# Performance work log

Measured on AMD Instinct MI355X. Metric: run time of the kernel, lower is better.

## Reference

```python
import math
import jax, jax.numpy as jnp
from jax import lax

D_MODEL = 1024
BATCH = 16
SEQ = 4096
DEPTH = 2
DEC_BATCH = 32
DEC_SEQ = 16
PAST_LEN = 1024

CHUNK = 64
D_MIX = 2 * D_MODEL
HEAD_DIM = 64
D_A = 3 * D_MIX // 8
H_A = D_A // HEAD_DIM
R_W = 64
R_A = 64
GN_EPS = 64e-5
D_B = 3 * D_MIX // 8
H_B = D_B // HEAD_DIM
N_GROUPS = 2
HPG = H_B // N_GROUPS
D_STATE = 128
CONV_W = 4
CONV_DIM = D_B + 2 * N_GROUPS * D_STATE
D_C = D_MIX - D_A - D_B
H_C = D_C // HEAD_DIM
SB_BLOCK = 128
W_SHIFT = 3 * D_A + R_W + R_A
O1 = W_SHIFT
O2 = O1 + D_A
O3 = O2 + D_B
O4 = O3 + CONV_DIM
O5 = O4 + H_B
O6 = O5 + D_C
O7 = O6 + D_C
O8 = O7 + D_C
N_IN = O8 + D_C
IN_SPLITS = (O1, O2, O3, O4, O5, O6, O7, O8)


def rms_norm(x, w, eps=1e-6):
    xf = x.astype(jnp.float32)
    y = xf * lax.rsqrt(jnp.mean(xf * xf, axis=-1, keepdims=True) + eps)
    return (y * w.astype(jnp.float32)).astype(x.dtype)


def token_shift(u, prev, mu):
    u_prev = jnp.concatenate([prev.astype(u.dtype), u[:, :-1]], axis=1)
    return u + (u_prev - u) * mu, u[:, -1:]


def rwkv7_branch(ua, gate, S0, shift0, p):
    B, T, _ = ua.shape
    f32 = jnp.float32
    us, new_shift = token_shift(ua, shift0, p['rwkv_mu'])
    r, k, v, w_lo, a_lo = jnp.split(us, [D_A, 2 * D_A, 3 * D_A, 3 * D_A + R_W], axis=-1)
    w_log = -jax.nn.softplus(-(p['rwkv_w0'] + jnp.tanh(w_lo) @ p['rwkv_w2']).astype(f32)) - 0.5
    decay = jnp.exp(-jnp.exp(w_log))
    a = jax.nn.sigmoid((p['rwkv_a0'] + a_lo @ p['rwkv_a2']).astype(f32))
    heads = lambda t: t.astype(f32).reshape(B, T, H_A, HEAD_DIM)
    r, k, v, decay, a = heads(r), heads(k), heads(v), heads(decay), heads(a)
    kk = k * p['rwkv_k_k'].astype(f32).reshape(H_A, HEAD_DIM)
    kk = kk / jnp.maximum(jnp.sqrt(jnp.sum(kk * kk, axis=-1, keepdims=True)), 1e-12)
    k = k * (1.0 + (a - 1.0) * p['rwkv_k_a'].astype(f32).reshape(H_A, HEAD_DIM))

    def step(S, inp):
        r_t, w_t, k_t, v_t, rm_t, ad_t = inp
        sa = jnp.einsum('bhij,bhj->bhi', S, rm_t)
        S = S * w_t[:, :, None, :] + sa[..., None] * ad_t[:, :, None, :] + v_t[..., None] * k_t[:, :, None, :]
        return S, jnp.einsum('bhij,bhj->bhi', S, r_t)

    seq = tuple(t.swapaxes(0, 1) for t in (r, decay, k, v, -kk, kk * a))
    S_T, y = lax.scan(step, S0.astype(f32), seq)
    y = y.swapaxes(0, 1)
    mean = jnp.mean(y, axis=-1, keepdims=True)
    var = jnp.mean(jnp.square(y - mean), axis=-1, keepdims=True)
    y = (y - mean) * lax.rsqrt(var + GN_EPS) * p['rwkv_ln_w'].astype(f32).reshape(H_A, HEAD_DIM) \
        + p['rwkv_ln_b'].astype(f32).reshape(H_A, HEAD_DIM)
    y = y + jnp.sum(r * k * p['rwkv_r_k'].astype(f32), axis=-1, keepdims=True) * v
    out = y.reshape(B, T, D_A) * jax.nn.silu(gate.astype(f32))
    return out.astype(ua.dtype), S_T.astype(S0.dtype), new_shift.astype(shift0.dtype)


def ssd_chunked(x, dt, A, Bm, Cm, S0):
    Bsz, T = x.shape[:2]
    Q = math.gcd(T, CHUNK)
    nC = T // Q
    ch = lambda t: t.reshape(Bsz, nC, Q, *t.shape[2:])
    x, dt, Bm, Cm = ch(x), ch(dt), ch(Bm), ch(Cm)
    xdt = x * dt[..., None]
    a_cs = jnp.cumsum(dt * A, axis=2).transpose(0, 1, 3, 4, 2)
    tril = jnp.tril(jnp.ones((Q, Q), dtype=bool))
    seg = jnp.exp(jnp.where(tril, a_cs[..., :, None] - a_cs[..., None, :], -jnp.inf))
    scores = jnp.einsum('bcqgn,bcsgn->bcgqs', Cm, Bm)[:, :, :, None] * seg
    y_diag = jnp.einsum('bcgmqs,bcsgmp->bcqgmp', scores, xdt)
    decay_to_end = jnp.exp(a_cs[..., -1:] - a_cs)
    chunk_states = jnp.einsum('bcsgn,bcgms,bcsgmp->bcgmpn', Bm, decay_to_end, xdt)
    chunk_decay = jnp.exp(a_cs[..., -1])

    def step(S, inp):
        st, dec = inp
        return S * dec[..., None, None] + st, S

    S_T, S_in = lax.scan(step, S0, (chunk_states.swapaxes(0, 1), chunk_decay.swapaxes(0, 1)))
    S_in = S_in.swapaxes(0, 1)
    y_off = jnp.einsum('bcqgn,bcgmpn,bcgmq->bcqgmp', Cm, S_in, jnp.exp(a_cs))
    return (y_diag + y_off).reshape(Bsz, T, *x.shape[3:]), S_T


def mamba2_branch(z, xbc, dt_raw, S0, conv0, p):
    B, T, _ = xbc.shape
    f32 = jnp.float32
    xpad = jnp.concatenate([conv0.astype(xbc.dtype), xbc], axis=1)
    new_conv = xpad[:, T:]
    cw = p['ssm_conv_w'].astype(f32)
    conv = sum((xpad[:, i:i + T].astype(f32) * cw[i] for i in range(CONV_W)), start=p['ssm_conv_b'].astype(f32))
    xbc = jax.nn.silu(conv)
    xs, Bm, Cm = jnp.split(xbc, [D_B, D_B + N_GROUPS * D_STATE], axis=-1)
    xs = xs.reshape(B, T, N_GROUPS, HPG, HEAD_DIM)
    Bm = Bm.reshape(B, T, N_GROUPS, D_STATE)
    Cm = Cm.reshape(B, T, N_GROUPS, D_STATE)
    dt = jax.nn.softplus(dt_raw.astype(f32) + p['ssm_dt_bias'].astype(f32)).reshape(B, T, N_GROUPS, HPG)
    A = -jnp.exp(p['ssm_A_log'].astype(f32)).reshape(N_GROUPS, HPG)
    S0g = S0.astype(f32).reshape(B, N_GROUPS, HPG, HEAD_DIM, D_STATE)
    y, S_T = ssd_chunked(xs, dt, A, Bm, Cm, S0g)
    y = y + p['ssm_D'].astype(f32).reshape(N_GROUPS, HPG, 1) * xs
    y = y.reshape(B, T, D_B) * jax.nn.silu(z.astype(f32))
    y = rms_norm(y.reshape(B, T, N_GROUPS, D_B // N_GROUPS),
                 p['ssm_norm_w'].reshape(N_GROUPS, D_B // N_GROUPS), 1e-5).reshape(B, T, D_B)
    return y.astype(z.dtype), S_T.reshape(B, H_B, HEAD_DIM, D_STATE).astype(S0.dtype), new_conv.astype(conv0.dtype)


def stick_breaking_block(q, k, v, q_start):
    f32 = jnp.float32
    z = jnp.einsum('bhqd,bhkd->bhqk', q.astype(f32), k.astype(f32)) * (HEAD_DIM ** -0.5)
    q_pos = q_start + jnp.arange(q.shape[2])
    k_pos = jnp.arange(k.shape[2])
    causal = k_pos[None, :] < q_pos[:, None]
    log_keep = jnp.where(causal, jax.nn.log_sigmoid(-z), 0.0)
    log_tail = lax.cumsum(log_keep, axis=3, reverse=True) - log_keep
    att = jnp.where(causal, jnp.exp(jax.nn.log_sigmoid(z) + log_tail), 0.0)
    return jnp.einsum('bhqk,bhkd->bhqd', att, v.astype(f32))


def stick_breaking_branch(q, k, v, gate, k_cache, v_cache, p):
    B, T, _ = q.shape
    heads = lambda t: t.reshape(B, T, H_C, HEAD_DIM).transpose(0, 2, 1, 3)
    q = rms_norm(heads(q), p['sb_q_norm_w'])
    k = rms_norm(heads(k), p['sb_k_norm_w'])
    v = heads(v)
    P = k_cache.shape[2]
    k_all = jnp.concatenate([k_cache.astype(k.dtype), k], axis=2)
    v_all = jnp.concatenate([v_cache.astype(v.dtype), v], axis=2)
    outs = []
    for start in range(0, T, SB_BLOCK):
        end = min(T, start + SB_BLOCK)
        outs.append(stick_breaking_block(q[:, :, start:end], k_all[:, :, :P + end], v_all[:, :, :P + end], P + start))
    o = jnp.concatenate(outs, axis=2).transpose(0, 2, 1, 3).reshape(B, T, D_C)
    o = o * jax.nn.silu(gate.astype(jnp.float32))
    return o.astype(gate.dtype), k, v


def hybrid_layer(x, p, S_rwkv, shift, S_ssm, conv_buf, k_cache, v_cache):
    h = rms_norm(x, p['norm_w'])
    u = h @ p['w_in']
    ua, ga, zb, xbc, dtb, qc, kc, vc, gc = jnp.split(u, IN_SPLITS, axis=-1)
    oa, S_rwkv, shift = rwkv7_branch(ua, ga, S_rwkv, shift, p)
    ob, S_ssm, conv_buf = mamba2_branch(zb, xbc, dtb, S_ssm, conv_buf, p)
    oc, k_new, v_new = stick_breaking_branch(qc, kc, vc, gc, k_cache, v_cache, p)
    y = x + (jnp.concatenate([oa, ob, oc], axis=-1) @ p['w_out']).astype(x.dtype)
    return y, (S_rwkv, shift, S_ssm, conv_buf, k_new, v_new)


def setup_inputs(seed: int = 0) -> dict:
    key = jax.random.key(seed)
    ks = iter(jax.random.split(key, 40))
    f32 = jnp.float32
    nrm = lambda shape, s: s * jax.random.normal(next(ks), shape, f32)
    uni = lambda shape, lo, hi: jax.random.uniform(next(ks), shape, f32, minval=lo, maxval=hi)
    x_prompt = nrm((BATCH, SEQ, D_MODEL), 1.0)
    x_sample = nrm((DEC_BATCH, DEC_SEQ, D_MODEL), 1.0)
    state_rwkv = nrm((DEPTH, DEC_BATCH, H_A, HEAD_DIM, HEAD_DIM), 0.5)
    state_rwkv_shift = nrm((DEPTH, DEC_BATCH, 1, W_SHIFT), 1.0)
    state_ssm = nrm((DEPTH, DEC_BATCH, H_B, HEAD_DIM, D_STATE), 0.1)
    state_conv = nrm((DEPTH, DEC_BATCH, CONV_W - 1, CONV_DIM), 1.0)
    cache_sb_k = nrm((DEPTH, DEC_BATCH, H_C, PAST_LEN, HEAD_DIM), 1.0)
    cache_sb_v = nrm((DEPTH, DEC_BATCH, H_C, PAST_LEN, HEAD_DIM), 1.0)
    norm_w = 1.0 + nrm((DEPTH, D_MODEL), 0.02)
    w_in = nrm((DEPTH, D_MODEL, N_IN), D_MODEL ** -0.5)
    w_out = nrm((DEPTH, D_MIX, D_MODEL), 0.5 * D_MIX ** -0.5)
    rwkv_mu = uni((DEPTH, W_SHIFT), 0.0, 1.0)
    rwkv_w0 = uni((DEPTH, D_A), -4.0, 1.0)
    rwkv_w2 = nrm((DEPTH, R_W, D_A), 0.5 * R_W ** -0.5)
    rwkv_a0 = nrm((DEPTH, D_A), 0.5)
    rwkv_a2 = nrm((DEPTH, R_A, D_A), 0.5 * R_A ** -0.5)
    rwkv_k_k = 0.85 + nrm((DEPTH, D_A), 0.02)
    rwkv_k_a = 1.0 + nrm((DEPTH, D_A), 0.02)
    rwkv_r_k = nrm((DEPTH, H_A, HEAD_DIM), 0.1)
    rwkv_ln_w = 1.0 + nrm((DEPTH, D_A), 0.02)
    rwkv_ln_b = nrm((DEPTH, D_A), 0.02)
    ssm_conv_w = nrm((DEPTH, CONV_W, CONV_DIM), CONV_W ** -0.5)
    ssm_conv_b = nrm((DEPTH, CONV_DIM), 0.02)
    dt0 = jnp.exp(uni((DEPTH, H_B), math.log(1e-3), math.log(1e-1)))
    ssm_dt_bias = dt0 + jnp.log(-jnp.expm1(-dt0))
    ssm_A_log = jnp.log(uni((DEPTH, H_B), 1.0, 16.0))
    ssm_D = 1.0 + nrm((DEPTH, H_B), 0.1)
    ssm_norm_w = 1.0 + nrm((DEPTH, D_B), 0.02)
    sb_q_norm_w = 1.0 + nrm((DEPTH, HEAD_DIM), 0.02)
    sb_k_norm_w = 1.0 + nrm((DEPTH, HEAD_DIM), 0.02)
    return {'x_prompt': x_prompt, 'x_sample': x_sample,
            'state_rwkv': state_rwkv, 'state_rwkv_shift': state_rwkv_shift,
# ... rest of the reference not shown
```

## Files before the change

kernel.hip:

```cpp
#include <hip/hip_runtime.h>
#include <hip/hip_cooperative_groups.h>
#include <cstdio>
namespace cg = cooperative_groups;

typedef unsigned short u16;
typedef __attribute__((ext_vector_type(8))) short bf16x8;
typedef __attribute__((ext_vector_type(4))) float f32x4;
typedef __attribute__((ext_vector_type(4))) unsigned u32x4;
typedef __attribute__((ext_vector_type(2))) unsigned u32x2;
#define DI __device__ __forceinline__

constexpr int DM = 1024, NB = 16, SEQ = 4096, NSB = 32, SSEQ = 16, PAST = 1024;
constexpr int MP = NB * SEQ, MS = NSB * SSEQ, MT = MP + MS;
constexpr int DA = 768, HA = 12, DB = 768, HB = 12, HPG = 6, DS = 128, CD = 1280, DC = 512, HC = 8;
constexpr int WSH = 2432;
constexpr int O1 = 2432, O2 = 3200, O3 = 3968, O4 = 5248, O5 = 5260, O6 = 5772, O7 = 6284, O8 = 6796, NIN = 7308;
constexpr int NP = 7424, NU = 6400;
constexpr int cGA = 0, cZB = 768, cGC = 1536, cUA = 2048, cXBC = 4480, cQ = 5760, cDT = 6272, cK = 6400, cV = 6912;
constexpr long oYP = 0;
constexpr long oYS = oYP + (long)MP * DM;
constexpr long oPRW = oYS + (long)MS * DM;
constexpr long oPSH = oPRW + 2L * NB * HA * 64 * 64;
constexpr long oPSS = oPSH + 2L * NB * WSH;
constexpr long oPCV = oPSS + 2L * NB * HB * 64 * DS;
constexpr long oPK = oPCV + 2L * NB * 3 * CD;
constexpr long oPV = oPK + 2L * NB * HC * SEQ * 64;
constexpr long oSRW = oPV + 2L * NB * HC * SEQ * 64;
constexpr long oSSH = oSRW + 2L * NSB * HA * 64 * 64;
constexpr long oSSS = oSSH + 2L * NSB * WSH;
constexpr long oSCV = oSSS + 2L * NSB * HB * 64 * DS;
constexpr long oSK = oSCV + 2L * NSB * 3 * CD;
constexpr long oSV = oSK + 2L * NSB * HC * SSEQ * 64;
constexpr size_t wsWIN = 0;
constexpr size_t wsWOUT = wsWIN + 2ull * NP * 1024 * 2;
constexpr size_t wsXN = wsWOUT + 2ull * 1024 * 2048 * 2;
constexpr size_t wsU = wsXN + (size_t)MT * 1024 * 2;
constexpr size_t wsSSQ = wsU + (size_t)MT * NU * 2;
constexpr size_t wsCNT = wsSSQ + (size_t)MT * 2 * 4;
constexpr size_t wsEND = wsCNT + 256;

constexpr int PW_N = 19;
__device__ __constant__ int pw_idx[PW_N] = {8,11,12,13,14,15,16,17,18,19,20,21,22,23,24,25,26,27,28};
__device__ __constant__ int pw_size[PW_N] = {2048,4864,1536,98304,1536,98304,1536,1536,1536,1536,1536,10240,2560,24,24,24,1536,128,128};
__device__ __constant__ int pw_off[PW_N] = {0,2048,6912,8448,106752,108288,206592,208128,209664,211200,212736,214272,224512,227072,227136,227200,227264,228800,228928};
constexpr size_t wsPW = wsEND;
constexpr size_t wsEND2 = wsPW + 229056ull * 4;
#define PW(p, k) ((const float*)((p).ws + wsPW) + PWOFF_##k)
#define PWOFF_8 0
#define PWOFF_11 2048
#define PWOFF_12 6912
#define PWOFF_13 8448
#define PWOFF_14 106752
#define PWOFF_15 108288
#define PWOFF_16 206592
#define PWOFF_17 208128
#define PWOFF_18 209664
#define PWOFF_19 211200
#define PWOFF_20 212736
#define PWOFF_21 214272
#define PWOFF_22 224512
#define PWOFF_23 227072
#define PWOFF_24 227136
#define PWOFF_25 227200
#define PWOFF_26 227264
#define PWOFF_27 228800
#define PWOFF_28 228928

struct Params {
  const float* in[29];
  float* out;
  char* ws;
};

typedef __attribute__((ext_vector_type(2))) float f32x2_t;
typedef __attribute__((ext_vector_type(2))) __bf16 bf16x2_t;
DI u16 f2bf(float x) { return __builtin_bit_cast(u16, (__bf16)x); }
DI float bf2f(u16 v) { return __uint_as_float(((unsigned)v) << 16); }
DI unsigned pack2(float a, float b) { f32x2_t v = {a, b}; return __builtin_bit_cast(unsigned, __builtin_convertvector(v, bf16x2_t)); }
template <int CTRL> DI float dppf(float x) { return __int_as_float(__builtin_amdgcn_update_dpp(0, __float_as_int(x), CTRL, 0xF, 0xF, true)); }
template <int PAT> DI float swzf(float x) { return __int_as_float(__builtin_amdgcn_ds_swizzle(__float_as_int(x), PAT)); }
DI float bperm(float x, int srclane) { return __int_as_float(__builtin_amdgcn_ds_bpermute(srclane << 2, __float_as_int(x))); }
DI float sx1(float x) { return dppf<0xB1>(x); }
DI float sx2(float x) { return dppf<0x4E>(x); }
DI float sx4(float x) { return swzf<0x101F>(x); }
DI float sx8(float x) { return swzf<0x201F>(x); }
DI float sx16(float x) { return swzf<0x401F>(x); }
DI float red16(float v) { v += dppf<0x128>(v); v += dppf<0x124>(v); v += dppf<0x122>(v); v += dppf<0x121>(v); return v; }
DI float wave_sum(float v, int lane) {
  v = red16(v); v += sx16(v); v += bperm(v, lane ^ 32);
  return v;
}
DI float frcp(float x) { return __builtin_amdgcn_rcpf(x); }
DI float silu(float x) { return x * frcp(1.f + __expf(-x)); }
DI float softplusf(float x) { return fmaxf(x, 0.f) + __logf(1.f + __expf(-fabsf(x))); }
DI float dpp_xor1(float x) { return __int_as_float(__builtin_amdgcn_update_dpp(0, __float_as_int(x), 0xB1, 0xF, 0xF, true)); }
DI float dpp_xor2(float x) { return __int_as_float(__builtin_amdgcn_update_dpp(0, __float_as_int(x), 0x4E, 0xF, 0xF, true)); }
DI bf16x8 ldfrag(const u16* base, int ld, int row, int k) {
  return *(const bf16x8*)(base + row * ld + k);
}
// ... 27 lines not shown
  const int otid = opaque_tid(wv);
  for (int a = 0; a < PW_N; ++a) {
    const float* src = p.in[pw_idx[a]];
    float* dst = (float*)(p.ws + wsPW) + pw_off[a];
    for (int i = blockIdx.x * 256 + otid; i < pw_size[a]; i += gridDim.x * 256) dst[i] = src[i];
  }
  float* T = (float*)smc;
  const int tid = otid;
  const int nWin = (NP / 64) * 16, nWout = 32 * 16;
  const int total = 2 * (nWin + nWout);
  for (int t = blockIdx.x; t < total; t += gridDim.x) {
    int layer = t / (nWin + nWout), r = t % (nWin + nWout);
    __syncthreads();
    if (r < nWin) {
      int n0 = (r / 16) * 64, k0 = (r % 16) * 64;
      const float* W = p.in[9] + (size_t)layer * DM * NIN;
      const float* nw = p.in[8] + layer * DM;
      int nn = tid & 63, sc = src_col(n0 + nn);
      for (int kk = tid >> 6; kk < 64; kk += 4)
        T[kk * 65 + nn] = sc >= 0 ? W[(size_t)(k0 + kk) * NIN + sc] * nw[k0 + kk] : 0.f;
      __syncthreads();
      u16* D = (u16*)(p.ws + wsWIN) + (size_t)layer * NP * 1024;
      int kk = tid & 63;
      for (int n2 = tid >> 6; n2 < 64; n2 += 4) D[(size_t)(n0 + n2) * 1024 + k0 + kk] = f2bf(T[kk * 65 + n2]);
    } else {
      r -= nWin;
      int k0 = (r / 16) * 64, n0 = (r % 16) * 64;
      const float* W = p.in[10] + (size_t)layer * 2048 * 1024;
      const float* snw = p.in[26] + layer * DB;
      int nn = tid & 63;
      for (int kk = tid >> 6; kk < 64; kk += 4) {
        int k = k0 + kk;
        float s = (k >= 768 && k < 1536) ? snw[k - 768] : 1.f;
        T[kk * 65 + nn] = W[(size_t)k * 1024 + n0 + nn] * s;
      }
      __syncthreads();
      u16* D = (u16*)(p.ws + wsWOUT) + (size_t)layer * 1024 * 2048;
      int kk = tid & 63;
      for (int n2 = tid >> 6; n2 < 64; n2 += 4) D[(size_t)(n0 + n2) * 2048 + k0 + kk] = f2bf(T[kk * 65 + n2]);
    }
  }
}

DI void phase_norm(int wv, const Params& p, int layer) {
  const int otid = opaque_tid(wv);
  const int wave = otid >> 6, lane = otid & 63;
  u16* XN = (u16*)(p.ws + wsXN);
  for (long row = blockIdx.x * 4 + wave; row < MT; row += gridDim.x * 4) {
    const float4* x = (const float4*)xrow(p, layer, row);
    float4 v[4];
    float ss = 0.f;
#pragma unroll
    for (int i = 0; i < 4; ++i) {
      { const f32x4 t4 = __builtin_nontemporal_load((const f32x4*)x + lane + 64 * i); v[i] = float4{t4[0], t4[1], t4[2], t4[3]}; }
      ss += v[i].x * v[i].x + v[i].y * v[i].y + v[i].z * v[i].z + v[i].w * v[i].w;
    }
    ss = wave_sum(ss, lane);
    float rs = rsqrtf(ss * (1.f / 1024.f) + 1e-6f);
    u32x2* o = (u32x2*)(XN + row * 1024);
#pragma unroll
    for (int i = 0; i < 4; ++i) {
      u32x2 w;
      w[0] = pack2(v[i].x * rs, v[i].y * rs);
      w[1] = pack2(v[i].z * rs, v[i].w * rs);
      o[lane + 64 * i] = w;
    }
  }
  float* ssq = (float*)(p.ws + wsSSQ);
  for (long i = (long)blockIdx.x * 256 + otid; i < (long)MT * 2; i += (long)gridDim.x * 256) ssq[i] = 0.f;
  if (blockIdx.x == 0 && otid == 0) { ((int*)(p.ws + wsCNT))[layer] = 0; ((int*)(p.ws + wsCNT))[layer + 2] = 0; }
}

DI int swz(int row, int c) { return row * 128 + ((c ^ ((row >> 1) & 7)) << 4); }

DI void gemm_mainloop(int wv, const u16* __restrict__ A, long lda, long a_kstep, const u16* __restrict__ Bt, long ldb, int K,
                      char* smc, f32x4 (&acc)[4][4], const bool seg = false, const float* sc0 = nullptr, const float* sc1 = nullptr) {
  const int otid = opaque_tid(wv);
  const int tid = otid, lane = tid & 63, wave = tid >> 6, wm = wave >> 1, wn = wave & 1;
  char* As = smc;
  char* Bs = smc + 32768;
#pragma unroll
  for (int i = 0; i < 4; ++i)
#pragma unroll
    for (int j = 0; j < 4; ++j) acc[i][j] = f32x4{0.f, 0.f, 0.f, 0.f};
  u32x4 ra[4], rb[4], ra2[4], rb2[4];
  const int lr = tid >> 3, lc = tid & 7;
  const u16* ag = A + (long)lr * lda + lc * 8;
  const u16* bg = Bt + (long)lr * ldb + lc * 8;
  const int nk = K / 64;
#pragma unroll
  for (int i = 0; i < 4; ++i) {
    ra[i] = *(const u32x4*)(ag + (long)(32 * i) * lda);
    rb[i] = *(const u32x4*)(bg + (long)(32 * i) * ldb);
  }
#pragma unroll
  for (int i = 0; i < 4; ++i) {
    ra2[i] = *(const u32x4*)(ag + (long)(32 * i) * lda + a_kstep);
    rb2[i] = *(const u32x4*)(bg + (long)(32 * i) * ldb + 64);
  }
  __syncthreads();
#pragma unroll
  for (int i = 0; i < 4; ++i) {
    *(u32x4*)(As + swz(lr + 32 * i, lc)) = ra[i];
    *(u32x4*)(Bs + swz(lr + 32 * i, lc)) = rb[i];
  }
  __syncthreads();
  const int fr = lane & 15, fq = lane >> 4;
#define GEMM_STEP(kt, cur, fa, fb, wa, wb)                                                                       \
  {                                                                                                              \
    {     \
      const int kf = min((kt) + 2, nk - 1);                                                                      \
      _Pragma("unroll") for (int i = 0; i < 4; ++i) {                                                            \
        fa[i] = *(const u32x4*)(ag + (long)(32 * i) * lda + (long)kf * a_kstep);                                 \
        fb[i] = *(const u32x4*)(bg + (long)(32 * i) * ldb + kf * 64);                                            \
      }                                                                                                          \
    }                                                                                                            \
    const char* as = As + (cur) * 16384;                                                                         \
    const char* bs = Bs + (cur) * 16384;                                                                         \
    _Pragma("unroll") for (int ks = 0; ks < 2; ++ks) {                                                           \
      bf16x8 af[4], bfr[4];                                                                                      \
      _Pragma("unroll") for (int i = 0; i < 4; ++i) {                                                            \
        af[i] = *(const bf16x8*)(as + swz(wm * 64 + i * 16 + fr, ks * 4 + fq));                                  \
        bfr[i] = *(const bf16x8*)(bs + swz(wn * 64 + i * 16 + fr, ks * 4 + fq));                                 \
// ... 56 lines not shown
#pragma unroll
      for (int n = 0; n < 4; ++n)
#pragma unroll
        for (int jj = 0; jj < 4; ++jj) nwr[n][jj] = nw[n * 16 + 4 * fq + jj] * sc;
#pragma unroll
      for (int i = 0; i < 4; ++i) {
        float ss = 0.f;
#pragma unroll
        for (int n = 0; n < 4; ++n)
#pragma unroll
          for (int jj = 0; jj < 4; ++jj) ss += acc[i][n][jj] * acc[i][n][jj];
        ss += sx16(ss);
        ss += bperm(ss, lane ^ 32);
        const float rs = rsqrtf(ss * (1.f / 64.f) + 1e-6f);
#pragma unroll
        for (int n = 0; n < 4; ++n)
#pragma unroll
          for (int jj = 0; jj < 4; ++jj) acc[i][n][jj] *= rs * nwr[n][jj];
      }
    }
    if (colbase < NU) {
      u16* blk = U + (size_t)(colbase >> 6) * MT * 64 + ((size_t)tm * 128 + wm * 64) * 64;
      u16* R = (u16*)smc + wave * (64 * 72);
#pragma unroll
      for (int i = 0; i < 4; ++i)
#pragma unroll
        for (int n = 0; n < 4; ++n) {
          u32x2 pk;
          pk[0] = pack2(acc[i][n][0], acc[i][n][1]);
          pk[1] = pack2(acc[i][n][2], acc[i][n][3]);
          *(u32x2*)(R + (i * 16 + fr) * 72 + n * 16 + 4 * fq) = pk;
        }
#pragma unroll
      for (int k = 0; k < 8; ++k) {
        const int id = lane + 64 * k, r = id >> 3, c = id & 7;
        __builtin_nontemporal_store(*(const u32x4*)(R + r * 72 + c * 8), (u32x4*)(blk + r * 64 + c * 8));
      }
    } else {
      const bool kk = colbase < cV;
      const int head = (colbase - (kk ? cK : cV)) >> 6;
#pragma unroll
      for (int i = 0; i < 4; ++i) {
        const long row = (long)tm * 128 + wm * 64 + i * 16 + fr;
        float* dst;
        if (row < MP) {
          long b = row >> 12, tt = row & 4095;
          dst = p.out + (kk ? oPK : oPV) + ((((long)layer * NB + b) * HC + head) * SEQ + tt) * 64;
        } else {
          long r2 = row - MP, b = r2 >> 4, tt = r2 & 15;
          dst = p.out + (kk ? oSK : oSV) + ((((long)layer * NSB + b) * HC + head) * SSEQ + tt) * 64;
        }
#pragma unroll
        for (int n = 0; n < 4; ++n)
          __builtin_nontemporal_store(acc[i][n], (f32x4*)(dst + n * 16 + 4 * fq));
      }
    }
  }
}

DI void phase_outproj(int wv, const Params& p, int layer, char* smc) {
  const int otid = opaque_tid(wv);
  const u16* U = (const u16*)(p.ws + wsU);
  const u16* W = (const u16*)(p.ws + wsWOUT) + (size_t)layer * 1024 * 2048;
  const int lane = otid & 63, wave = otid >> 6, wm = wave >> 1, wn = wave & 1;
  const int fr = lane & 15, fq = lane >> 4;
  const int NTN = 8, NTM = MT / 128;
  const int xcd = blockIdx.x & 7, slot = blockIdx.x >> 3, nslots = gridDim.x >> 3;
  const int nmt = (NTM - xcd + 7) >> 3;
  for (int tl = slot; tl < nmt * NTN; tl += nslots) {
    const int tn = tl % NTN, tm = (tl / NTN) * 8 + xcd;
    f32x4 acc[4][4];
    float sc0[4], sc1[4];
    {
      const float* SSQ = (const float*)(p.ws + wsSSQ);
#pragma unroll
      for (int i = 0; i < 4; ++i) {
        const long row = (long)tm * 128 + wm * 64 + i * 16 + fr;
        sc0[i] = rsqrtf(SSQ[row * 2 + 0] * (1.f / 384.f) + 1e-5f);
        sc1[i] = rsqrtf(SSQ[row * 2 + 1] * (1.f / 384.f) + 1e-5f);
      }
    }
    gemm_mainloop(wv, U + (size_t)tm * 128 * 64, 64, (long)MT * 64, W + (size_t)tn * 128 * 2048, 2048, 2048, smc, acc, true, sc0, sc1);
#pragma unroll
    for (int i = 0; i < 4; ++i) {
      const long row = (long)tm * 128 + wm * 64 + i * 16 + fr;
      const float* xi = xrow(p, layer, row);
      float* yo = p.out + row * DM;
#pragma unroll
      for (int n = 0; n < 4; ++n) {
        const int col = tn * 128 + wn * 64 + n * 16 + 4 * fq;
        const f32x4 x4 = __builtin_nontemporal_load((const f32x4*)(xi + col));
        __builtin_nontemporal_store(x4 + acc[i][n], (f32x4*)(yo + col));
      }
    }
  }
}

DI void rwkv_item(int wv, const Params& p, int layer, int b, int h, bool samp, char* smc, bool dry) {
  const int otid = opaque_tid(wv);
  const int tid = otid, lane = tid & 63, w = tid >> 6, fr = lane & 15, fq = lane >> 4;
  const int lt = tid >> 4, lp = tid & 15;
  const int T = samp ? SSEQ : SEQ;
  const long row0 = samp ? (long)MP + b * SSEQ : (long)b * SEQ;
  u16* U = (u16*)(p.ws + wsU);
  float* CL = (float*)smc;
  float* AabF = CL + 2048;
  float* PC = AabF + 512;
// ... 18 lines not shown
  const float* shift0 = p.in[3] + ((size_t)layer * NSB + b) * WSH;
  const int hc = layer * DA + h * 64;
  int oc[5];
  float muc[5][4];
#pragma unroll
  for (int seg = 0; seg < 5; ++seg) {
    oc[seg] = (seg < 3 ? seg * 768 + h * 64 : (seg == 3 ? 2304 : 2368)) + 4 * lp;
#pragma unroll
    for (int e = 0; e < 4; ++e) muc[seg][e] = mu[oc[seg] + e];
  }
  float kkc[4], kac[4], rkc[4], lnw[4], lnb[4];
#pragma unroll
  for (int e = 0; e < 4; ++e) {
    kkc[e] = PW(p, 16)[hc + 4 * lp + e];
    kac[e] = PW(p, 17)[hc + 4 * lp + e];
    rkc[e] = PW(p, 18)[hc + 4 * lp + e];
    lnw[e] = PW(p, 19)[hc + 4 * lp + e];
    lnb[e] = PW(p, 20)[hc + 4 * lp + e];
  }
  const float w0c = PW(p, 12)[hc + 16 * w + fr], a0c = PW(p, 14)[hc + 16 * w + fr];
  bf16x8 bw[2], ba[2];
#pragma unroll
  for (int ks = 0; ks < 2; ++ks)
#pragma unroll
    for (int e = 0; e < 8; ++e) {
      const int j = 32 * ks + 8 * fq + e;
      bw[ks][e] = (short)f2bf(w2[(size_t)j * DA + 16 * w + fr]);
      ba[ks][e] = (short)f2bf(a2[(size_t)j * DA + 16 * w + fr]);
    }
  f32x4 Sacc[4];
  __syncthreads();
  {
    const float* s0 = p.in[2] + (((size_t)layer * NSB + b) * HA + h) * 4096;
#pragma unroll
    for (int nt = 0; nt < 4; ++nt)
#pragma unroll
      for (int jj = 0; jj < 4; ++jj) {
        const int i = 16 * w + 4 * fq + jj, j = 16 * nt + fr;
        float v = samp ? s0[i * 64 + j] : 0.f;
        Sacc[nt][jj] = v;
        Sb[i * 72 + j] = f2bf(v);
      }
    for (int id = tid; id < (2 * 64 * 40 + 64) / 2; id += 256) ((unsigned*)VT)[id] = 0u;
    for (int id = tid; id < (3 * 2 * 16 * 40) / 2; id += 256) ((unsigned*)Aak)[id] = 0u;
  }
  u32x2 cu[2][5], pu[2][5], gq[2];
  auto issue_loads = [&](int t0) {
#pragma unroll
    for (int u = 0; u < 2; ++u) {
      const int tt = min(t0 + lt + 16 * u, T - 1);
      const long row = row0 + tt;
#pragma unroll
      for (int seg = 0; seg < 5; ++seg) {
        cu[u][seg] = __builtin_nontemporal_load((const u32x2*)(U + uidx(row, cUA + oc[seg])));
        pu[u][seg] = *(const u32x2*)(U + uidx(tt > 0 ? row - 1 : row, cUA + oc[seg]));
      }
      gq[u] = __builtin_nontemporal_load((const u32x2*)(U + uidx(row, cGA + h * 64 + 4 * lp)));
    }
  };
  issue_loads(0);
  for (int t0 = 0; t0 < T; t0 += 32) {
    int fr_l = fr, fq_l = fq, lt_l = lt, lp_l = lp, w_l = w;
    asm volatile("" : "+v"(fr_l), "+v"(fq_l), "+v"(lt_l), "+v"(lp_l), "+v"(w_l));
    const int fr = fr_l, fq = fq_l, lt = lt_l, lp = lp_l, w = w_l;
    const int nsub = (T - t0) >= 32 ? 2 : 1;
    float rkv[2][3][4];
#pragma unroll
    for (int u = 0; u < 2; ++u) {
      const int tok = lt + 16 * u;
#pragma unroll
      for (int seg = 0; seg < 5; ++seg) {
        float c[4], pv[4], o[4];
        c[0] = __uint_as_float(cu[u][seg][0] << 16); c[1] = __uint_as_float(cu[u][seg][0] & 0xffff0000u);
        c[2] = __uint_as_float(cu[u][seg][1] << 16); c[3] = __uint_as_float(cu[u][seg][1] & 0xffff0000u);
        pv[0] = __uint_as_float(pu[u][seg][0] << 16); pv[1] = __uint_as_float(pu[u][seg][0] & 0xffff0000u);
        pv[2] = __uint_as_float(pu[u][seg][1] << 16); pv[3] = __uint_as_float(pu[u][seg][1] & 0xffff0000u);
        if (t0 + tok == 0) {
#pragma unroll
          for (int e = 0; e < 4; ++e) pv[e] = samp ? shift0[oc[seg] + e] : 0.f;
        }
#pragma unroll
        for (int e = 0; e < 4; ++e) o[e] = c[e] + (pv[e] - c[e]) * muc[seg][e];
        if (seg < 3) {
#pragma unroll
          for (int e = 0; e < 4; ++e) rkv[u][seg][e] = o[e];
        } else {
          if (seg == 3) {
#pragma unroll
            for (int e = 0; e < 4; ++e) o[e] = 1.f - 2.f * frcp(1.f + __expf(2.f * o[e]));
          }
          u32x2 pk;
          pk[0] = pack2(o[0], o[1]);
          pk[1] = pack2(o[2], o[3]);
          *(u32x2*)&(seg == 3 ? TWb : TAb)[tok * 72 + 4 * lp] = pk;
        }
      }
    }
    const u32x2 gate0 = gq[0], gate1 = gq[1];
    issue_loads(min(t0 + 32, T - 1));
    __syncthreads();
#pragma unroll
    for (int u = 0; u < 2; ++u) {
      f32x4 accw = {0.f, 0.f, 0.f, 0.f}, acca = {0.f, 0.f, 0.f, 0.f};
#pragma unroll
      for (int ks = 0; ks < 2; ++ks) {
        accw = MFMA16(ldfrag(TWb, 72, 16 * u + fr, 32 * ks + 8 * fq), bw[ks], accw);
        acca = MFMA16(ldfrag(TAb, 72, 16 * u + fr, 32 * ks + 8 * fq), ba[ks], acca);
      }
      float lw[4], pre[4];
#pragma unroll
// ... 130 lines not shown
        for (int e = 0; e < 8; ++e) bfg[e] = (short)src[(s0 + e) * 72 + 16 * nt + fr];
        Sacc[nt] = MFMA16(af, bfg, Sacc[nt]);
        const float pc = PC[u * 64 + 16 * nt + fr];
#pragma unroll
        for (int jj = 0; jj < 4; ++jj) {
          Sacc[nt][jj] *= pc;
          Sb[(16 * w + 4 * fq + jj) * 72 + 16 * nt + fr] = f2bf(Sacc[nt][jj]);
        }
      }
    }
    __syncthreads();
#pragma unroll
    for (int u = 0; u < 2; ++u) {
      const int tok = lt + 16 * u;
      const float4 y4 = *(const float4*)&YY[tok * 64 + 4 * lp];
      const float y[4] = {y4.x, y4.y, y4.z, y4.w};
      float s1 = y[0] + y[1] + y[2] + y[3];
      s1 = red16(s1);
      const float mean = s1 * (1.f / 64.f);
      float s2 = 0.f;
#pragma unroll
      for (int e = 0; e < 4; ++e) { const float d = y[e] - mean; s2 += d * d; }
      s2 = red16(s2);
      const float rstd = rsqrtf(s2 * (1.f / 64.f) + 64e-5f);
      const float rkd = RKD[tok];
      const u32x2 gate = u ? gate1 : gate0;
      const float g[4] = {__uint_as_float(gate[0] << 16), __uint_as_float(gate[0] & 0xffff0000u),
                          __uint_as_float(gate[1] << 16), __uint_as_float(gate[1] & 0xffff0000u)};
      float o[4];
#pragma unroll
      for (int e = 0; e < 4; ++e) o[e] = ((y[e] - mean) * rstd * lnw[e] + lnb[e] + rkd * rkv[u][2][e]) * silu(g[e]);
      u32x2 pk;
      pk[0] = pack2(o[0], o[1]);
      pk[1] = pack2(o[2], o[3]);
      if (!dry && u < nsub) *(u32x2*)(U + uidx(row0 + t0 + tok, cGA + h * 64 + 4 * lp)) = pk;
    }
    __syncthreads();
  }
  if (!dry) {
    float* so = p.out + (samp ? oSRW + (((size_t)layer * NSB + b) * HA + h) * 4096 : oPRW + (((size_t)layer * NB + b) * HA + h) * 4096);
#pragma unroll
    for (int nt = 0; nt < 4; ++nt)
#pragma unroll
      for (int jj = 0; jj < 4; ++jj) so[(16 * w + 4 * fq + jj) * 64 + 16 * nt + fr] = Sacc[nt][jj];
    float* sh = p.out + (samp ? oSSH + ((size_t)layer * NSB + b) * WSH : oPSH + ((size_t)layer * NB + b) * WSH);
    if (tid < 192) {
      int col = (tid >> 6) * 768 + h * 64 + (tid & 63);
      sh[col] = bf2f(U[uidx(row0 + T - 1, cUA + col)]);
    }
    if (h == 0 && tid < 128) sh[2304 + tid] = bf2f(U[uidx(row0 + T - 1, cUA + 2304 + tid)]);
  }
}

DI void phase_conv(int wv, const Params& p, int layer) {
  const int otid = opaque_tid(wv);
  const int tid = otid;
  u16* U = (u16*)(p.ws + wsU);
  const int c8 = tid & 7, run = tid >> 3;
  const int NITEM = NB * 20 + NSB * 20;
  for (int it = blockIdx.x; it < NITEM; it += gridDim.x) {
    const bool samp = it >= NB * 20;
    const int ii = samp ? it - NB * 20 : it;
    const int b = ii / 20, cb = ii % 20;
    const int T = samp ? SSEQ : SEQ;
    const int RL = samp ? 1 : 128;
    const bool active = samp ? (run < 16) : true;
    const long row0 = samp ? (long)MP + b * SSEQ : (long)b * SEQ;
    const int chan = cb * 64 + c8 * 8;
    const float* cw = PW(p, 21) + (size_t)layer * 4 * CD + chan;
    const float* cbp = PW(p, 22) + layer * CD + chan;
    const float* conv0 = p.in[5] + ((size_t)layer * NSB + b) * 3 * CD + chan;
    float* co = p.out + (samp ? oSCV + ((size_t)layer * NSB + b) * 3 * CD : oPCV + ((size_t)layer * NB + b) * 3 * CD) + chan;
    float cwr[4][8], cbr[8];
#pragma unroll
    for (int e = 0; e < 8; ++e) {
      cbr[e] = cbp[e];
#pragma unroll
      for (int i = 0; i < 4; ++i) cwr[i][e] = cw[i * CD + e];
    }
    const int tstart = run * RL;
    u16* colp = U + uidx(row0, cXBC + chan);
    u32x4 w0 = {0u, 0u, 0u, 0u}, w1 = w0, w2 = w0;
    if (active) {
      if (tstart >= 3) {
        w0 = *(const u32x4*)(colp + (long)(tstart - 3) * 64);
        w1 = *(const u32x4*)(colp + (long)(tstart - 2) * 64);
        w2 = *(const u32x4*)(colp + (long)(tstart - 1) * 64);
      } else if (samp) {
#pragma unroll
        for (int i = 0; i < 3; ++i) {
          const int tt = tstart - 3 + i;
          u32x4 v;
          if (tt >= 0) v = *(const u32x4*)(colp + (long)tt * 64);
          else {
#pragma unroll
            for (int e = 0; e < 4; ++e) v[e] = pack2(conv0[(tt + 3) * CD + 2 * e], conv0[(tt + 3) * CD + 2 * e + 1]);
          }
          if (i == 0) w0 = v; else if (i == 1) w1 = v; else w2 = v;
        }
      }
    }
    __syncthreads();
    if (active) {
      for (int tb = tstart; tb < tstart + RL; tb += 4) {
        u32x4 wn[4];
#pragma unroll
        for (int u = 0; u < 4; ++u)
          if (tb + u < tstart + RL) wn[u] = __builtin_nontemporal_load((const u32x4*)(colp + (long)(tb + u) * 64));
#pragma unroll
        for (int u = 0; u < 4; ++u) {
          const int t = tb + u;
          if (t < tstart + RL) {
            const u32x4 w3 = wn[u];
        float val[8];
#pragma unroll
            for (int e = 0; e < 4; ++e) {
              val[2 * e] = cbr[2 * e] + cwr[0][2 * e] * __uint_as_float(w0[e] << 16) + cwr[1][2 * e] * __uint_as_float(w1[e] << 16) +
                           cwr[2][2 * e] * __uint_as_float(w2[e] << 16) + cwr[3][2 * e] * __uint_as_float(w3[e] << 16);
              val[2 * e + 1] = cbr[2 * e + 1] + cwr[0][2 * e + 1] * __uint_as_float(w0[e] & 0xffff0000u) +
                               cwr[1][2 * e + 1] * __uint_as_float(w1[e] & 0xffff0000u) + cwr[2][2 * e + 1] * __uint_as_float(w2[e] & 0xffff0000u) +
                               cwr[3][2 * e + 1] * __uint_as_float(w3[e] & 0xffff0000u);
            }
            u32x4 pk;
#pragma unroll
            for (int e = 0; e < 4; ++e) pk[e] = pack2(silu(val[2 * e]), silu(val[2 * e + 1]));
            *(u32x4*)(colp + (long)t * 64) = pk;
            if (t >= T - 3) {
              float* d = co + (t - (T - 3)) * CD;
#pragma unroll
              for (int e = 0; e < 4; ++e) {
                d[2 * e] = __uint_as_float(w3[e] << 16);
                d[2 * e + 1] = __uint_as_float(w3[e] & 0xffff0000u);
              }
            }
            w0 = w1; w1 = w2; w2 = w3;
          }
        }
      }
    }
    __syncthreads();
  }
}

DI void mamba_item(int wv, const Params& p, int layer, int b, int h, bool samp, char* smc, bool dry) {
  const int otid = opaque_tid(wv);
  const int tid = otid, lane = tid & 63, wave = tid >> 6, fr = lane & 15, fq = lane >> 4;
  const int T = samp ? SSEQ : SEQ;
  const long row0 = samp ? (long)MP + b * SSEQ : (long)b * SEQ;
  const int g = h / HPG;
  u16* U = (u16*)(p.ws + wsU);
  float* SSQ = (float*)(p.ws + wsSSQ);
  u16* Cm = (u16*)smc;
  u16* Bm = Cm + 32 * 136;
  u16* Xd = Bm + 32 * 136;
  u16* Xe = Xd + 32 * 72;
  u16* Mx = Xe + 32 * 72;
  u16* Sb = Mx + 32 * 40;
  u16* Zs = Sb + 64 * 136;
  float* fdt = (float*)(Zs + 32 * 72);
  float* fac = fdt + 32;
  float* fde = fac + 32;
  const float dtb = PW(p, 23)[layer * HB + h];
  const float Aneg = -__expf(PW(p, 24)[layer * HB + h]);
  const float Dh = PW(p, 25)[layer * HB + h];
  const int zt = tid >> 3, zc = (tid & 7) * 8;
  const int br = tid >> 4, bc = (tid & 15) * 8;
  const u16* xsp = U + uidx(row0, cXBC + h * 64 + zc);
  const u16* zp = U + uidx(row0, cZB + h * 64 + zc);
  const u16* bp0 = U + uidx(row0, cXBC + 768 + g * 128 + bc);
  const u16* cp0 = U + uidx(row0, cXBC + 1024 + g * 128 + bc);
  const u16* dtp = U + uidx(row0, cDT + h);
  f32x4 Sacc[8];
  __syncthreads();
  {
    const float* s0 = p.in[4] + (((size_t)layer * NSB + b) * HB + h) * 64 * DS;
#pragma unroll
    for (int nt = 0; nt < 8; ++nt)
#pragma unroll
      for (int j = 0; j < 4; ++j) {
        int pp = 16 * wave + 4 * fq + j, n = 16 * nt + fr;
        float v = samp ? s0[pp * DS + n] : 0.f;
        Sacc[nt][j] = v;
        Sb[pp * 136 + n] = f2bf(v);
      }
  }
  u32x4 xr, zr, br0, br1, cr0, cr1;
  float dtr = 0.f;
  auto issue = [&](int t0) {
    const u32x4 z4 = {0u, 0u, 0u, 0u};
    xr = zr = br0 = br1 = cr0 = cr1 = z4;
    if (t0 + zt < T) {
      xr = __builtin_nontemporal_load((const u32x4*)(xsp + (long)(t0 + zt) * 64));
      zr = __builtin_nontemporal_load((const u32x4*)(zp + (long)(t0 + zt) * 64));
    }
    if (t0 + br < T) {
      br0 = *(const u32x4*)(bp0 + (long)(t0 + br) * 64);
      cr0 = *(const u32x4*)(cp0 + (long)(t0 + br) * 64);
    }
    if (t0 + br + 16 < T) {
      br1 = *(const u32x4*)(bp0 + (long)(t0 + br + 16) * 64);
      cr1 = *(const u32x4*)(cp0 + (long)(t0 + br + 16) * 64);
    }
    if (tid < 32) dtr = (t0 + tid < T) ? bf2f(dtp[(long)(t0 + tid) * 64]) : 0.f;
  };
  issue(0);
  for (int t0 = 0; t0 < T; t0 += 32) {
    const int nv = min(32, T - t0);
    if (tid < 32) {
      const int t = tid;
      float dt = (t < nv) ? softplusf(dtr + dtb) : 0.f;
      float a = dt * Aneg;
#pragma unroll
      for (int o = 1; o < 32; o <<= 1) {
        float v = bperm(a, t - o);
        if (t >= o) a += v;
      }
      float last = bperm(a, 31);
      fdt[t] = dt; fac[t] = a; fde[t] = __expf(last - a);
    }
    *(u32x4*)&Bm[br * 136 + bc] = br0;
    *(u32x4*)&Bm[(br + 16) * 136 + bc] = br1;
    *(u32x4*)&Cm[br * 136 + bc] = cr0;
    *(u32x4*)&Cm[(br + 16) * 136 + bc] = cr1;
    *(u32x4*)&Zs[zt * 72 + zc] = zr;
    __syncthreads();
    {
      const float dt = fdt[zt], dde = dt * fde[zt];
      u32x4 pk, pe;
#pragma unroll
      for (int e = 0; e < 4; ++e) {
        const float lo = __uint_as_float(xr[e] << 16), hi = __uint_as_float(xr[e] & 0xffff0000u);
        pk[e] = pack2(lo * dt, hi * dt);
        pe[e] = pack2(lo * dde, hi * dde);
      }
      *(u32x4*)&Xd[zt * 72 + zc] = pk;
      *(u32x4*)&Xe[zt * 72 + zc] = pe;
    }
    {
      const int mq = wave >> 1, ns = wave & 1;
      f32x4 G = {0.f, 0.f, 0.f, 0.f};
#pragma unroll
      for (int ks = 0; ks < 4; ++ks)
        G = MFMA16(ldfrag(Cm, 136, 16 * mq + fr, 32 * ks + 8 * fq), ldfrag(Bm, 136, 16 * ns + fr, 32 * ks + 8 * fq), G);
#pragma unroll
      for (int j = 0; j < 4; ++j) {
        const int q = 16 * mq + 4 * fq + j, s = 16 * ns + fr;
        float m = (s <= q) ? G[j] * __expf(fac[q] - fac[s]) : 0.f;
        Mx[q * 40 + s] = f2bf(m);
      }
    }
    if (t0 + 32 < T) issue(t0 + 32);
    __syncthreads();
    {
      const int mq = wave >> 1;
      float ssq[4] = {0.f, 0.f, 0.f, 0.f};
#pragma unroll
      for (int pi = 0; pi < 2; ++pi) {
// ... 142 lines not shown
#pragma unroll
    for (int j = 0; j < 4; ++j) {
      const int ql = 16 * wave + 4 * fq + j;
      const int qpos = qpos0 + ql;
      float lk[4], sfx[4], tot[4];
#pragma unroll
      for (int n = 0; n < 4; ++n) {
        const int kpos = 64 * kt + 16 * n + fr;
        lk[n] = (kpos < qpos) ? -softplusf(z[n][j]) : 0.f;
        float v = lk[n];
        v += dppf<0x101>(v);
        v += dppf<0x102>(v);
        v += dppf<0x104>(v);
        v += dppf<0x108>(v);
        sfx[n] = v;
        tot[n] = swzf<0x0010>(v);
      }
      float later = carry[j];
#pragma unroll
      for (int n = 3; n >= 0; --n) {
        const int kpos = 64 * kt + 16 * n + fr;
        float tail = (sfx[n] - lk[n]) + later;
        float att = (kpos < qpos) ? __expf(z[n][j] + lk[n] + tail) : 0.f;
        Ps[ql * 72 + 16 * n + fr] = f2bf(att);
        later += tot[n];
      }
      carry[j] = later;
      if (ql < nq) cmax = fmaxf(cmax, later);
    }
    cmax = fmaxf(cmax, dppf<0x128>(cmax)); cmax = fmaxf(cmax, dppf<0x124>(cmax)); cmax = fmaxf(cmax, dppf<0x122>(cmax)); cmax = fmaxf(cmax, dppf<0x121>(cmax));
    cmax = fmaxf(cmax, sx16(cmax)); cmax = fmaxf(cmax, bperm(cmax, lane ^ 32));
    if (lane == 0) flag[(itn & 1) * 4 + wave] = cmax;
#pragma unroll
    for (int ks = 0; ks < 2; ++ks) {
      bf16x8 a = ldfrag(Ps, 72, 16 * wave + fr, 32 * ks + 8 * fq);
#pragma unroll
      for (int dn = 0; dn < 4; ++dn) O[dn] = MFMA16(a, ldfrag(VT + (((16 * dn + fr) >> 2) << 3), 72, 16 * dn + fr, 32 * ks + 8 * fq), O[dn]);
    }
  }
#pragma unroll
  for (int j = 0; j < 4; ++j) {
    const int ql = 16 * wave + 4 * fq + j;
    if (!dry && ql < nq) {
#pragma unroll
      for (int dn = 0; dn < 4; ++dn) {
        u16* gp = U + uidx(rowq0 + ql, cGC + h * 64 + 16 * dn + fr);
        *gp = f2bf(O[dn][j] * silu(bf2f(*gp)));
      }
    }
  }
}

constexpr int IT_RP = NB * HA, IT_MP = NB * HB, IT_RS = NSB * HA, IT_MS = NSB * HB, IT_SS = NSB * HC, IT_SP = NB * HC * (SEQ / 64);
constexpr int NITEMS = IT_RP + IT_MP + IT_RS + IT_MS + IT_SS + IT_SP;
DI void phase_mixers(int wv, const Params& p, int layer, char* smc, int dryType) {
  const int otid = opaque_tid(wv);
  __shared__ int s_item;
  int* cnt = (int*)(p.ws + wsCNT) + layer + (dryType >= 0 ? 2 : 0);
  const bool dry = dryType >= 0;
  for (;;) {
    __syncthreads();
    if (otid == 0) s_item = atomicAdd(cnt, 1);
    __syncthreads();
    int it = s_item;
    if (it >= NITEMS) break;
    int type, b, h, qb = 0; bool samp = false;
    if (it < IT_RP) { type = 0; b = it / HA; h = it % HA; }
    else if ((it -= IT_RP) < IT_MP) { type = 1; b = it / HB; h = it % HB; }
    else if ((it -= IT_MP) < IT_RS) { type = 0; samp = true; b = it / HA; h = it % HA; }
    else if ((it -= IT_RS) < IT_MS) { type = 1; samp = true; b = it / HB; h = it % HB; }
    else if ((it -= IT_MS) < IT_SS) { type = 2; samp = true; b = it / HC; h = it % HC; }
    else { it -= IT_SS; type = 2; qb = it % (SEQ / 64); int bh = it / (SEQ / 64); b = bh / HC; h = bh % HC; }
#ifndef ITEMS
#define ITEMS 7
#endif
    if (dry && type != dryType) continue;
    if (type == 0) { if (ITEMS & 1) { __builtin_amdgcn_s_setprio(3); rwkv_item(wv, p, layer, b, h, samp, smc, dry); __builtin_amdgcn_s_setprio(0); } }
    else if (type == 1) { if (ITEMS & 2) mamba_item(wv, p, layer, b, h, samp, smc, dry); }
    else { if (ITEMS & 4) sb_item(wv, p, layer, b, h, qb, samp, smc, dry); }
  }
}

DI void phase_mnorm(int wv, const Params& p) {
  const int otid = opaque_tid(wv);
  u16* U = (u16*)(p.ws + wsU);
  const float* SSQ = (const float*)(p.ws + wsSSQ);
  const long total = (long)MT * 96;
  for (long i = (long)blockIdx.x * 256 + otid; i < total; i += (long)gridDim.x * 256) {
    long row = i / 96;
    int c8 = (int)(i % 96), g = c8 / 48;
    float rs = rsqrtf(SSQ[row * 2 + g] * (1.f / 384.f) + 1e-5f);
    u32x4* ptr = (u32x4*)(U + uidx(row, cZB + c8 * 8));
    u32x4 v = *ptr;
#pragma unroll
    for (int e = 0; e < 4; ++e) {
      float lo = __uint_as_float(v[e] << 16) * rs, hi = __uint_as_float(v[e] & 0xffff0000u) * rs;
      v[e] = pack2(lo, hi);
    }
    *ptr = v;
  }
}

__global__ void __launch_bounds__(256, 2) fwd_kernel(Params p, int ph_lo, int ph_hi, int coop) {
  __shared__ __attribute__((aligned(16))) char smc[65536 - 64];
  const int wv = __builtin_amdgcn_readfirstlane(threadIdx.x >> 6);
#ifndef ONLY
#define ONLY 255
#endif
#define RUN(PH, BIT, CALL) if (ph_lo <= (PH) && (PH) <= ph_hi) { if (ONLY & (BIT)) { CALL; } if ((PH) < ph_hi && coop) cg::this_grid().sync(); }
  RUN(0, 1, phase_wprep(wv, p, smc))
#pragma unroll
  for (int layer = 0; layer < 2; ++layer) {
    const int pb = 1 + 5 * layer;
    RUN(pb + 0, 2, phase_norm(wv, p, layer))
    RUN(pb + 1, 4, phase_inproj(wv, p, layer, smc))
    RUN(pb + 2, 64, phase_conv(wv, p, layer))
#ifdef DRYTYPE
    if (ph_lo <= pb + 3 && pb + 3 <= ph_hi) {
#pragma unroll 1
      for (int pass = 0; pass < 2; ++pass) {
        phase_mixers(wv, p, layer, smc, pass == 0 ? DRYTYPE : -1);
        if (coop) cg::this_grid().sync();
      }
    }
#else
    RUN(pb + 3, 8, phase_mixers(wv, p, layer, smc, -1))
#endif
    RUN(pb + 4, 32, phase_outproj(wv, p, layer, smc))
  }
}

extern "C" void kernel_launch(void* const* d_in, const int* in_sizes, int n_in, void* d_out, int out_size, void* d_ws,
                              size_t ws_size, hipStream_t stream) {
  static int grid_blocks = 0;
  if (!grid_blocks) {
    int dev = 0, cus = 0, per_cu = 0;
    hipGetDevice(&dev);
    hipDeviceGetAttribute(&cus, hipDeviceAttributeMultiprocessorCount, dev);
    hipOccupancyMaxActiveBlocksPerMultiprocessor(&per_cu, fwd_kernel, 256, 0);
    if (per_cu < 1) per_cu = 1;
    if (per_cu > 2) per_cu = 2;
    grid_blocks = cus * per_cu;
  }
  Params p{};
  for (int i = 0; i < 29; ++i) p.in[i] = (const float*)d_in[i];
  p.out = (float*)d_out;
  p.ws = (char*)d_ws;
#ifdef MULTI_LAUNCH
  for (int ph = 0; ph <= 10; ++ph) {
    hipLaunchKernelGGL(fwd_kernel, dim3(grid_blocks), dim3(256), 0, stream, p, ph, ph, 0);
  }
#else
  int lo = 0, hi = 10, coop = 1;
  void* args[] = {&p, &lo, &hi, &coop};
  hipError_t e = hipLaunchCooperativeKernel((void*)fwd_kernel, dim3(grid_blocks), dim3(256), args, 0, stream);
  if (e != hipSuccess) fprintf(stderr, "cooperative launch failed: %s (grid %d)\n", hipGetErrorString(e), grid_blocks);
#endif
}
```

Measured before the change: 7.337 ms.

## Fold conv phase into mixer work queue with per-batch counters replacing grid barrier

The standalone depthwise-conv phase and its grid-wide barrier are removed. Conv work items now go into the dynamic mixer queue, placed after the prompt RWKV items. Each finished conv item bumps a per-batch atomic counter, and Mamba items spin until all 20 conv chunks for their batch are done, so RWKV and conv work can overlap instead of being serialized by a grid sync. Several nontemporal loads and stores are also changed to plain cached accesses. The risks are spin-waiting blocks holding CU slots, and possible deadlock if the item ordering does not guarantee conv items are claimed first.

```diff
diff --git a/kernel.hip b/kernel.hip
--- a/kernel.hip
+++ b/kernel.hip
@@ -45,6 +45,7 @@
 __device__ __constant__ int pw_off[PW_N] = {0,2048,6912,8448,106752,108288,206592,208128,209664,211200,212736,214272,224512,227072,227136,227200,227264,228800,228928};
 constexpr size_t wsPW = wsEND;
 constexpr size_t wsEND2 = wsPW + 229056ull * 4;
+constexpr size_t wsCV = wsEND2;
 #define PW(p, k) ((const float*)((p).ws + wsPW) + PWOFF_##k)
 #define PWOFF_8 0
 #define PWOFF_11 2048
@@ -178,7 +179,7 @@
     float ss = 0.f;
 #pragma unroll
     for (int i = 0; i < 4; ++i) {
-      { const f32x4 t4 = __builtin_nontemporal_load((const f32x4*)x + lane + 64 * i); v[i] = float4{t4[0], t4[1], t4[2], t4[3]}; }
+      v[i] = x[lane + 64 * i];
       ss += v[i].x * v[i].x + v[i].y * v[i].y + v[i].z * v[i].z + v[i].w * v[i].w;
     }
     ss = wave_sum(ss, lane);
@@ -195,6 +196,7 @@
   float* ssq = (float*)(p.ws + wsSSQ);
   for (long i = (long)blockIdx.x * 256 + otid; i < (long)MT * 2; i += (long)gridDim.x * 256) ssq[i] = 0.f;
   if (blockIdx.x == 0 && otid == 0) { ((int*)(p.ws + wsCNT))[layer] = 0; ((int*)(p.ws + wsCNT))[layer + 2] = 0; }
+  if (blockIdx.x == 0 && otid < 48) ((int*)(p.ws + wsCV))[layer * 48 + otid] = 0;
 }
 
 DI int swz(int row, int c) { return row * 128 + ((c ^ ((row >> 1) & 7)) << 4); }
@@ -357,7 +359,7 @@
         }
 #pragma unroll
         for (int n = 0; n < 4; ++n)
-          __builtin_nontemporal_store(acc[i][n], (f32x4*)(dst + n * 16 + 4 * fq));
+          *(float4*)(dst + n * 16 + 4 * fq) = float4{acc[i][n][0], acc[i][n][1], acc[i][n][2], acc[i][n][3]};
       }
     }
   }
@@ -482,10 +484,10 @@
       const long row = row0 + tt;
 #pragma unroll
       for (int seg = 0; seg < 5; ++seg) {
-        cu[u][seg] = __builtin_nontemporal_load((const u32x2*)(U + uidx(row, cUA + oc[seg])));
+        cu[u][seg] = *(const u32x2*)(U + uidx(row, cUA + oc[seg]));
         pu[u][seg] = *(const u32x2*)(U + uidx(tt > 0 ? row - 1 : row, cUA + oc[seg]));
       }
-      gq[u] = __builtin_nontemporal_load((const u32x2*)(U + uidx(row, cGA + h * 64 + 4 * lp)));
+      gq[u] = *(const u32x2*)(U + uidx(row, cGA + h * 64 + 4 * lp));
     }
   };
   issue_loads(0);
@@ -722,13 +724,12 @@
   }
 }
 
-DI void phase_conv(int wv, const Params& p, int layer) {
+DI void conv_item(int wv, const Params& p, int layer, int it) {
   const int otid = opaque_tid(wv);
   const int tid = otid;
   u16* U = (u16*)(p.ws + wsU);
   const int c8 = tid & 7, run = tid >> 3;
-  const int NITEM = NB * 20 + NSB * 20;
-  for (int it = blockIdx.x; it < NITEM; it += gridDim.x) {
+  {
     const bool samp = it >= NB * 20;
     const int ii = samp ? it - NB * 20 : it;
     const int b = ii / 20, cb = ii % 20;
@@ -776,7 +777,7 @@
         u32x4 wn[4];
 #pragma unroll
         for (int u = 0; u < 4; ++u)
-          if (tb + u < tstart + RL) wn[u] = __builtin_nontemporal_load((const u32x4*)(colp + (long)(tb + u) * 64));
+          if (tb + u < tstart + RL) wn[u] = *(const u32x4*)(colp + (long)(tb + u) * 64);
 #pragma unroll
         for (int u = 0; u < 4; ++u) {
           const int t = tb + u;
@@ -808,7 +809,9 @@
         }
       }
     }
-    __syncthreads();
+    __threadfence();
+    __syncthreads();
+    if (tid == 0) atomicAdd((int*)(p.ws + wsCV) + layer * 48 + (samp ? 16 + b : b), 1);
   }
 }
 
@@ -860,8 +863,8 @@
     const u32x4 z4 = {0u, 0u, 0u, 0u};
     xr = zr = br0 = br1 = cr0 = cr1 = z4;
     if (t0 + zt < T) {
-      xr = __builtin_nontemporal_load((const u32x4*)(xsp + (long)(t0 + zt) * 64));
-      zr = __builtin_nontemporal_load((const u32x4*)(zp + (long)(t0 + zt) * 64));
+      xr = *(const u32x4*)(xsp + (long)(t0 + zt) * 64);
+      zr = *(const u32x4*)(zp + (long)(t0 + zt) * 64);
     }
     if (t0 + br < T) {
       br0 = *(const u32x4*)(bp0 + (long)(t0 + br) * 64);
@@ -873,6 +876,12 @@
     }
     if (tid < 32) dtr = (t0 + tid < T) ? bf2f(dtp[(long)(t0 + tid) * 64]) : 0.f;
   };
+  if (tid == 0) {
+    const int* cvp = (const int*)(p.ws + wsCV) + layer * 48 + (samp ? 16 + b : b);
+    while (__hip_atomic_load(cvp, __ATOMIC_RELAXED, __HIP_MEMORY_SCOPE_AGENT) < 20) __builtin_amdgcn_s_sleep(16);
+  }
+  __syncthreads();
+  __threadfence();
   issue(0);
   for (int t0 = 0; t0 < T; t0 += 32) {
     const int nv = min(32, T - t0);
@@ -1121,7 +1130,8 @@
 }
 
 constexpr int IT_RP = NB * HA, IT_MP = NB * HB, IT_RS = NSB * HA, IT_MS = NSB * HB, IT_SS = NSB * HC, IT_SP = NB * HC * (SEQ / 64);
-constexpr int NITEMS = IT_RP + IT_MP + IT_RS + IT_MS + IT_SS + IT_SP;
+constexpr int IT_CV = NB * 20 + NSB * 20;
+constexpr int NITEMS = IT_RP + IT_CV + IT_MP + IT_RS + IT_MS + IT_SS + IT_SP;
 DI void phase_mixers(int wv, const Params& p, int layer, char* smc, int dryType) {
   const int otid = opaque_tid(wv);
   __shared__ int s_item;
@@ -1133,9 +1143,10 @@
     __syncthreads();
     int it = s_item;
     if (it >= NITEMS) break;
-    int type, b, h, qb = 0; bool samp = false;
+    int type, b = 0, h = 0, qb = 0, cvit = 0; bool samp = false;
     if (it < IT_RP) { type = 0; b = it / HA; h = it % HA; }
-    else if ((it -= IT_RP) < IT_MP) { type = 1; b = it / HB; h = it % HB; }
+    else if ((it -= IT_RP) < IT_CV) { type = 3; cvit = it; }
+    else if ((it -= IT_CV) < IT_MP) { type = 1; b = it / HB; h = it % HB; }
     else if ((it -= IT_MP) < IT_RS) { type = 0; samp = true; b = it / HA; h = it % HA; }
     else if ((it -= IT_RS) < IT_MS) { type = 1; samp = true; b = it / HB; h = it % HB; }
     else if ((it -= IT_MS) < IT_SS) { type = 2; samp = true; b = it / HC; h = it % HC; }
@@ -1146,6 +1157,7 @@
     if (dry && type != dryType) continue;
     if (type == 0) { if (ITEMS & 1) { __builtin_amdgcn_s_setprio(3); rwkv_item(wv, p, layer, b, h, samp, smc, dry); __builtin_amdgcn_s_setprio(0); } }
     else if (type == 1) { if (ITEMS & 2) mamba_item(wv, p, layer, b, h, samp, smc, dry); }
+    else if (type == 3) conv_item(wv, p, layer, cvit);
     else { if (ITEMS & 4) sb_item(wv, p, layer, b, h, qb, samp, smc, dry); }
   }
 }
@@ -1180,12 +1192,11 @@
   RUN(0, 1, phase_wprep(wv, p, smc))
 #pragma unroll
   for (int layer = 0; layer < 2; ++layer) {
-    const int pb = 1 + 5 * layer;
+    const int pb = 1 + 4 * layer;
     RUN(pb + 0, 2, phase_norm(wv, p, layer))
     RUN(pb + 1, 4, phase_inproj(wv, p, layer, smc))
-    RUN(pb + 2, 64, phase_conv(wv, p, layer))
 #ifdef DRYTYPE
-    if (ph_lo <= pb + 3 && pb + 3 <= ph_hi) {
+    if (ph_lo <= pb + 2 && pb + 2 <= ph_hi) {
 #pragma unroll 1
       for (int pass = 0; pass < 2; ++pass) {
         phase_mixers(wv, p, layer, smc, pass == 0 ? DRYTYPE : -1);
@@ -1193,9 +1204,9 @@
       }
     }
 #else
-    RUN(pb + 3, 8, phase_mixers(wv, p, layer, smc, -1))
+    RUN(pb + 2, 8, phase_mixers(wv, p, layer, smc, -1))
 #endif
-    RUN(pb + 4, 32, phase_outproj(wv, p, layer, smc))
+    RUN(pb + 3, 32, phase_outproj(wv, p, layer, smc))
   }
 }
 
@@ -1216,11 +1227,11 @@
   p.out = (float*)d_out;
   p.ws = (char*)d_ws;
 #ifdef MULTI_LAUNCH
-  for (int ph = 0; ph <= 10; ++ph) {
+  for (int ph = 0; ph <= 8; ++ph) {
     hipLaunchKernelGGL(fwd_kernel, dim3(grid_blocks), dim3(256), 0, stream, p, ph, ph, 0);
   }
 #else
-  int lo = 0, hi = 10, coop = 1;
+  int lo = 0, hi = 8, coop = 1;
   void* args[] = {&p, &lo, &hi, &coop};
   hipError_t e = hipLaunchCooperativeKernel((void*)fwd_kernel, dim3(grid_blocks), dim3(256), args, 0, stream);
   if (e != hipSuccess) fprintf(stderr, "cooperative launch failed: %s (grid %d)\n", hipGetErrorString(e), grid_blocks);
```

Result: no change. 7.195 ms (-1.9%).
